# Performance work log

Measured on AMD Instinct MI355X. Metric: run time of the kernel, lower is better.

## Reference

```python
import math
import jax, jax.numpy as jnp
from jax import lax
import numpy as np

D_MODEL = 1024
BATCH = 32
SEQ = 256
DEPTH = 2
DEC_BATCH = 4
DEC_SEQ = 4096
PAST_LEN = 256

GRID_W = 64
HEAD_DIM = 64
A_HEADS = 8
A_KV_HEADS = 2
A_GROUP = A_HEADS // A_KV_HEADS
B_HEADS = 4
WINDOW = 128
BLOCK = 128
N_BAND = -(-WINDOW // BLOCK)
ROPE_BASE = 10000.0
ATT_SIZES = [A_HEADS * HEAD_DIM, A_KV_HEADS * HEAD_DIM, A_KV_HEADS * HEAD_DIM,
             B_HEADS * 2 * HEAD_DIM, B_HEADS * 2 * HEAD_DIM, B_HEADS * 2 * HEAD_DIM]
ATT_IN = sum(ATT_SIZES)
ATT_OUT = A_HEADS * HEAD_DIM + B_HEADS * 2 * HEAD_DIM
D_RNN = 1280
RNN_BLOCKS = 10
RNN_BW = D_RNN // RNN_BLOCKS
CONV_W = 4
CONV_LEFT = (CONV_W - 1) // 2
RGLRU_C = 8.0
D_FF = 4 * D_MODEL
N_ATT = (DEPTH + 1) // 2
N_REC = DEPTH // 2
EPS = 1e-6
SCALE = HEAD_DIM ** -0.5
NEG = -1e30


F32 = jnp.float32


def rmsnorm(x, g):
    xf = x.astype(F32)
    y = xf * lax.rsqrt(jnp.mean(xf * xf, axis=-1, keepdims=True) + EPS)
    return (y * g.astype(F32)).astype(x.dtype)


def ada_mod(cvec, w, b):
    m = jax.nn.silu(cvec) @ w + b
    return jnp.split(m[:, None, :], 6, axis=-1)


def modulate(h, shift, scale):
    return h * (1.0 + scale) + shift


def axial_rope_tables(n_tokens):
    rows = n_tokens // GRID_W
    r, cl = jnp.meshgrid(jnp.arange(rows, dtype=F32), jnp.arange(GRID_W, dtype=F32), indexing='ij')
    quarter = HEAD_DIM // 4
    inv = ROPE_BASE ** (-jnp.arange(quarter, dtype=F32) / quarter)
    ang = jnp.stack([r.reshape(-1)[:, None] * inv, cl.reshape(-1)[:, None] * inv], axis=1)
    return jnp.cos(ang)[:, None], jnp.sin(ang)[:, None]


def apply_rope(x, cos, sin):
    B, T, H, _ = x.shape
    xf = x.astype(F32).reshape(B, T, H, 2, 2, HEAD_DIM // 4)
    x1, x2 = xf[..., 0, :], xf[..., 1, :]
    out = jnp.stack([x1 * cos - x2 * sin, x1 * sin + x2 * cos], axis=-2)
    return out.reshape(B, T, H, HEAD_DIM).astype(x.dtype)


def rope_pairs(x, cos, sin):
    B, T, H, E = x.shape
    return apply_rope(x.reshape(B, T, 2 * H, HEAD_DIM), cos, sin).reshape(B, T, H, E)


def att_project(h, w_in):
    B, T, _ = h.shape
    idx = np.cumsum(ATT_SIZES)[:-1].tolist()
    qa, ka, va, qb, kb, vb = jnp.split(h @ w_in, idx, axis=-1)
    return (qa.reshape(B, T, A_HEADS, HEAD_DIM), ka.reshape(B, T, A_KV_HEADS, HEAD_DIM),
            va.reshape(B, T, A_KV_HEADS, HEAD_DIM), qb.reshape(B, T, B_HEADS, 2 * HEAD_DIM),
            kb.reshape(B, T, B_HEADS, 2 * HEAD_DIM), vb.reshape(B, T, B_HEADS, 2 * HEAD_DIM))


def sink_attention_dense(q, k, v, sink):
    B, Q, H, d = q.shape
    nq = Q // BLOCK
    qb = jnp.moveaxis(q.reshape(B, nq, BLOCK, A_KV_HEADS, A_GROUP, d), 1, 0)
    sink_l = sink.reshape(A_KV_HEADS, A_GROUP).astype(F32)

    def one(qi):
        s = jnp.einsum('bqkgd,bskd->bkgqs', qi, k).astype(F32) * SCALE
        sk = jnp.broadcast_to(sink_l[None, :, :, None, None], s.shape[:-1] + (1,))
        p = jax.nn.softmax(jnp.concatenate([s, sk], axis=-1), axis=-1)[..., :-1]
        return jnp.einsum('bkgqs,bskd->bqkgd', p.astype(v.dtype), v)

    o = lax.map(one, qb)
    return jnp.moveaxis(o, 0, 1).reshape(B, Q, H, d)


def banded_sink_attention(q, k, v, kc, vc, sink):
    B, T, H, d = q.shape
    nb = T // BLOCK
    L = kc.shape[1]
    qb = q.reshape(B, nb, BLOCK, A_KV_HEADS, A_GROUP, d)

    def band(t):
        tp = jnp.pad(t, ((0, 0), (N_BAND * BLOCK, N_BAND * BLOCK), (0, 0), (0, 0)))
        tp = tp.reshape(B, nb + 2 * N_BAND, BLOCK, A_KV_HEADS, d)
        return jnp.concatenate([tp[:, j:j + nb] for j in range(2 * N_BAND + 1)], axis=2)

    kb, vb = band(k), band(v)
    S = (2 * N_BAND + 1) * BLOCK
    start = jnp.arange(nb)[:, None] * BLOCK
    qpos = start + jnp.arange(BLOCK)[None]
    kpos = start + jnp.arange(S)[None] - N_BAND * BLOCK
    mask = ((jnp.abs(qpos[:, :, None] - kpos[:, None, :]) <= WINDOW)
            & (kpos[:, None, :] >= 0) & (kpos[:, None, :] < T))
    s_band = jnp.einsum('bnqkgd,bnskd->bnkgqs', qb, kb).astype(F32) * SCALE
    s_band = jnp.where(mask[None, :, None, None], s_band, NEG)
    s_ctx = jnp.einsum('bnqkgd,bskd->bnkgqs', qb, kc).astype(F32) * SCALE
    sk = jnp.broadcast_to(sink.reshape(A_KV_HEADS, A_GROUP).astype(F32)[None, None, :, :, None, None],
                          s_ctx.shape[:-1] + (1,))
    p = jax.nn.softmax(jnp.concatenate([s_ctx, s_band, sk], axis=-1), axis=-1)
    p_ctx = p[..., :L].astype(v.dtype)
    p_band = p[..., L:L + S].astype(v.dtype)
    o = (jnp.einsum('bnkgqs,bskd->bnqkgd', p_ctx, vc)
         + jnp.einsum('bnkgqs,bnskd->bnqkgd', p_band, vb))
    return o.reshape(B, T, H, d)


def diff_lambda(lam_qk, lambda_init):
    lq = lam_qk.astype(F32)
    return jnp.exp(jnp.sum(lq[0] * lq[1])) - jnp.exp(jnp.sum(lq[2] * lq[3])) + lambda_init


def diff_attention(q, k, v, lam):
    B, Q, H, E = q.shape
    d = E // 2
    k1, k2 = k[..., :d], k[..., d:]
    nq = Q // BLOCK
    qb = jnp.moveaxis(q.reshape(B, nq, BLOCK, H, E), 1, 0)

    def one(qi):
        s1 = jnp.einsum('bqhd,bshd->bhqs', qi[..., :d], k1).astype(F32) * SCALE
        s2 = jnp.einsum('bqhd,bshd->bhqs', qi[..., d:], k2).astype(F32) * SCALE
        w = jax.nn.softmax(s1, axis=-1) - lam * jax.nn.softmax(s2, axis=-1)
        return jnp.einsum('bhqs,bshe->bqhe', w.astype(v.dtype), v)

    o = lax.map(one, qb)
    return jnp.moveaxis(o, 0, 1).reshape(B, Q, H, E)


def att_merge(oa, ob, subln, lambda_init, w_out):
    B, T = oa.shape[:2]
    ob = rmsnorm(ob, subln) * (1.0 - lambda_init)
    return jnp.concatenate([oa.reshape(B, T, -1), ob.reshape(B, T, -1)], axis=-1) @ w_out


def att_mixer_context(h, w_in, w_out, sink, lam_qk, subln, lambda_init):
    qa, ka, va, qb, kb, vb = att_project(h, w_in)
    oa = sink_attention_dense(qa, ka, va, sink)
    ob = diff_attention(qb, kb, vb, diff_lambda(lam_qk, lambda_init))
    return att_merge(oa, ob, subln, lambda_init, w_out), (ka, va, kb, vb)


def att_mixer_latent(h, ck_a, cv_a, ck_b, cv_b, w_in, w_out, sink, lam_qk, subln, lambda_init):
    cos, sin = axial_rope_tables(h.shape[1])
    qa, ka, va, qb, kb, vb = att_project(h, w_in)
    qa, ka = apply_rope(qa, cos, sin), apply_rope(ka, cos, sin)
    qb, kb = rope_pairs(qb, cos, sin), rope_pairs(kb, cos, sin)
    oa = banded_sink_attention(qa, ka, va, ck_a.astype(ka.dtype), cv_a.astype(va.dtype), sink)
    k_all = jnp.concatenate([ck_b.astype(kb.dtype), kb], axis=1)
    v_all = jnp.concatenate([cv_b.astype(vb.dtype), vb], axis=1)
    ob = diff_attention(qb, k_all, v_all, diff_lambda(lam_qk, lambda_init))
    return att_merge(oa, ob, subln, lambda_init, w_out)


def centred_dwconv(x, w, b):
    T = x.shape[1]
    xp = jnp.pad(x, ((0, 0), (CONV_LEFT, CONV_W - 1 - CONV_LEFT), (0, 0)))
    y = b + xp[:, 0:T] * w[0]
    for j in range(1, CONV_W):
        y = y + xp[:, j:j + T] * w[j]
    return y


def block_diag(x, w, b):
    B, T, _ = x.shape
    return jnp.einsum('btnc,ncd->btnd', x.reshape(B, T, RNN_BLOCKS, RNN_BW), w).reshape(B, T, D_RNN) + b


def rglru_scan(x, w_a, b_a, w_x, b_x, lam, h0, reverse):
    r = jax.nn.sigmoid(block_diag(x, w_a, b_a).astype(F32))
    i = jax.nn.sigmoid(block_diag(x, w_x, b_x).astype(F32))
    log_a = -RGLRU_C * r * jax.nn.softplus(-lam.astype(F32))
    a = jnp.exp(log_a)
    u = jnp.sqrt(-jnp.expm1(2.0 * log_a)) * (i * x.astype(F32))

    def step(hc, au):
        hc = au[0] * hc + au[1]
        return hc, hc

    hT, hs = lax.scan(step, h0.astype(F32), (jnp.moveaxis(a, 1, 0), jnp.moveaxis(u, 1, 0)), reverse=reverse)
    return jnp.moveaxis(hs, 0, 1), hT


def rec_mixer(h, h0_f, h0_b, w_in, conv_w, conv_b, w_a, b_a, w_x, b_x, lam, w_out):
    gate, xr = jnp.split(h @ w_in, 2, axis=-1)
    xr = centred_dwconv(xr, conv_w, conv_b)
    hf, sf = rglru_scan(xr, w_a[0], b_a[0], w_x[0], b_x[0], lam[0], h0_f, False)
    hb, sb = rglru_scan(xr, w_a[1], b_a[1], w_x[1], b_x[1], lam[1], h0_b, True)
    y = (hf + hb).astype(h.dtype) * jax.nn.gelu(gate)
    return y @ w_out, sf, sb


def sq_relu_mlp(h, w1, w2):
    return jnp.square(jax.nn.relu(h @ w1)) @ w2


def setup_inputs(seed: int = 0) -> dict:
    key = jax.random.key(seed)
    ks = jax.random.split(key, 32)

    def nrm(k, shape, scale=1.0):
        return jax.random.normal(k, shape, F32) * scale

    a0 = jax.random.uniform(ks[29], (N_REC, 2, D_RNN), F32, minval=0.9, maxval=0.999)
    a1 = a0 ** (1.0 / RGLRU_C)
    return {
        'x_prompt': nrm(ks[0], (BATCH, SEQ, D_MODEL)),
        'x_sample': nrm(ks[1], (DEC_BATCH, DEC_SEQ, D_MODEL)),
        'cache_a_k': nrm(ks[2], (DEC_BATCH, N_ATT, PAST_LEN, A_KV_HEADS, HEAD_DIM)),
        'cache_a_v': nrm(ks[3], (DEC_BATCH, N_ATT, PAST_LEN, A_KV_HEADS, HEAD_DIM)),
        'cache_b_k': nrm(ks[4], (DEC_BATCH, N_ATT, PAST_LEN, B_HEADS, 2 * HEAD_DIM)),
        'cache_b_v': nrm(ks[5], (DEC_BATCH, N_ATT, PAST_LEN, B_HEADS, 2 * HEAD_DIM)),
        'state_fwd': nrm(ks[6], (DEC_BATCH, N_REC, D_RNN), 0.5),
        'state_bwd': nrm(ks[7], (DEC_BATCH, N_REC, D_RNN), 0.5),
        'c': nrm(ks[8], (DEC_BATCH, D_MODEL)),
        'c_ctx': nrm(ks[9], (D_MODEL,)),
        'norm1': 1.0 + nrm(ks[10], (DEPTH, D_MODEL), 0.02),
        'norm2': 1.0 + nrm(ks[11], (DEPTH, D_MODEL), 0.02),
        'w_ada': nrm(ks[12], (DEPTH, D_MODEL, 6 * D_MODEL), 0.5 * D_MODEL ** -0.5),
        'b_ada': nrm(ks[13], (DEPTH, 6 * D_MODEL), 0.02),
        'w_mlp1': nrm(ks[14], (DEPTH, D_MODEL, D_FF), D_MODEL ** -0.5),
        'w_mlp2': nrm(ks[15], (DEPTH, D_FF, D_MODEL), D_FF ** -0.5),
        'att_w_in': nrm(ks[16], (N_ATT, D_MODEL, ATT_IN), D_MODEL ** -0.5),
        'att_w_out': nrm(ks[17], (N_ATT, ATT_OUT, D_MODEL), ATT_OUT ** -0.5),
# ... rest of the reference not shown
```

## Files before the change

### kernel.hip

```cpp
#include <hip/hip_runtime.h>
#include <cstdio>
#include <cstdint>
#include <cmath>
namespace pg8 {
#define PG8_LAS __attribute__((address_space(3)))
typedef unsigned short bf16_t;
typedef short bf16x8 __attribute__((ext_vector_type(8)));
typedef float f32x4 __attribute__((ext_vector_type(4)));
typedef unsigned u32x4 __attribute__((ext_vector_type(4)));
constexpr int BM = 256, BK = 64, HALF = 128, HTB = HALF * BK * 2  , STAGE_BYTES = 8 * HTB, NXCD = 8, WGM = 8;

__host__ __device__ __forceinline__ int lds_byte(int r, int c) { const int st = (r >> 4) * 2 + (c >> 5), rr = r & 15, cc = c & 31, ob = rr * 64 + cc * 2; return st * 1024 + (ob ^ (((ob >> 9) & 1) << 5)); }
__host__ __device__ __forceinline__ void stage_rc(int b, int& R, int& C) { const int st = b / 1024, sb = b % 1024, swz = sb ^ (((sb >> 9) & 1) << 5); R = (st >> 1) * 16 + swz / 64; C = (st & 1) * 32 + (swz % 64) / 2; }
__host__ __device__ __forceinline__ int perm32(int rho) { const int n = rho >> 4, i = rho & 15; return 8 * (i >> 2) + 4 * n + (i & 3); }

struct Unit { int pm, pn; };
struct Gemm { const bf16_t* A; const bf16_t* Bt; int M, N, K; };

struct StaticOrder {
    int nM, nN, nwg, G, c;
    __host__ __device__ void init(int M, int N, int G_, int c_, int bmr = BM) { nM = M / bmr; nN = N / BM; nwg = nM * nN; G = G_; c = c_; }
    __host__ __device__ bool next(int i, Unit& u) const {
        const long L = (long)i * G + c; if (L >= nwg) return false;
        int wgid = (int)L; { const int q = nwg / NXCD, r = nwg % NXCD, xcd = wgid % NXCD, off = wgid / NXCD; wgid = (xcd < r ? xcd * (q + 1) : r * (q + 1) + (xcd - r) * q) + off; }
        const int nig = WGM * nN, gid = wgid / nig, fm = gid * WGM, gsz = (nM - fm) < WGM ? (nM - fm) : WGM;
        u.pm = fm + ((wgid % nig) % gsz); u.pn = (wgid % nig) / gsz; return true;
    }
    __device__ __forceinline__ void a_ready(const Unit&) const {}
    __device__ __forceinline__ void done(const Unit&) const {}
};

__device__ __forceinline__ unsigned cvt_pk_bf16(float lo, float hi) { unsigned r; asm volatile("v_cvt_pk_bf16_f32 %0, %1, %2" : "=v"(r) : "v"(lo), "v"(hi)); return r; }
typedef float f32x2 __attribute__((ext_vector_type(2)));
typedef unsigned u32x2 __attribute__((ext_vector_type(2)));
constexpr int T_CTX = 8192, QKV_LD = 2304;
struct EpiInProj {
    static constexpr bool PERM = true, AFTER_DRAIN = false;
    bf16_t* QKV; float* out; const f32x2* rope;
    template <int MR> __device__ __forceinline__ void operator()(const f32x4 (&acc)[2][2][MR][2], const Unit& u, int wr, int wc, int fr, int fq) const {
        constexpr int HRr = MR * 32, BMR = 2 * HRr, WRO = HRr / 2;
        const bool hi_half = fq >= 2;
#pragma unroll
        for (int bj = 0; bj < 2; ++bj) {
            const int colbase = u.pn * BM + bj * HALF + wc * 32;
            const bool rope_col = (colbase < 640 || (colbase >= 768 && colbase < 1792));
            long ooff = -1; int ow = 0, cs = 0;
            if (colbase >= 512 && colbase < 640) { ooff = 25165824; ow = 128; cs = 512; }
            else if (colbase >= 640 && colbase < 768) { ooff = 26214400; ow = 128; cs = 640; }
            else if (colbase >= 1280 && colbase < 1792) { ooff = 27262976; ow = 512; cs = 1280; }
            else if (colbase >= 1792) { ooff = 31457280; ow = 512; cs = 1792; }
#pragma unroll
            for (int ai = 0; ai < 2; ++ai)
#pragma unroll
                for (int m = 0; m < MR; ++m) {
                    const int rowg = u.pm * BMR + ai * HRr + wr * WRO + m * 16;
                    const bool lat = rowg >= T_CTX;
                    const int row = rowg + fr;
                    f32x4 v[2] = {acc[ai][bj][m][0], acc[ai][bj][m][1]};
                    if (rope_col && lat) {
                        const int t = (row - T_CTX) & 4095;
                        const int pos = (wc & 1) ? (t & 63) : (t >> 6);
                        const f32x4* rp = (const f32x4*)(rope + pos * 16 + 8 * (fq & 1));
#pragma unroll
                        for (int n = 0; n < 2; ++n) {
                            const f32x4 c01 = rp[2 * n], c23 = rp[2 * n + 1];
                            const float cs_[4] = {c01[0], c01[2], c23[0], c23[2]}, sn_[4] = {c01[1], c01[3], c23[1], c23[3]};
#pragma unroll
                            for (int e = 0; e < 4; ++e) {
                                const float p = __shfl_xor(v[n][e], 32);
                                v[n][e] = hi_half ? (p * sn_[e] + v[n][e] * cs_[e]) : (v[n][e] * cs_[e] - p * sn_[e]);
                            }
                        }
                    }
                    bf16_t* qp = QKV + (size_t)row * QKV_LD + colbase + 8 * fq;
                    u32x4 w; w.x = cvt_pk_bf16(v[0][0], v[0][1]); w.y = cvt_pk_bf16(v[0][2], v[0][3]); w.z = cvt_pk_bf16(v[1][0], v[1][1]); w.w = cvt_pk_bf16(v[1][2], v[1][3]);
                    *(u32x4*)qp = w;
                    if (ooff >= 0 && !lat) { float* op = out + ooff + (size_t)row * ow + (colbase - cs) + 8 * fq; *(f32x4*)op = v[0]; *(f32x4*)(op + 4) = v[1]; }
                }
        }
    }
};
constexpr int X_SPLIT = 16384;
template <bool IN_F32>
struct EpiRes {
    static constexpr bool PERM = true, AFTER_DRAIN = false;
    const float* xin_ctx; const float* xin_lat; bf16_t* XA; bf16_t* XB; const float* gate; int row0;
    template <int MR> __device__ __forceinline__ void operator()(const f32x4 (&acc)[2][2][MR][2], const Unit& u, int wr, int wc, int fr, int fq) const {
        constexpr int HRr = MR * 32, BMR = 2 * HRr, WRO = HRr / 2;
        const int rowt = row0 + u.pm * BMR;
#pragma unroll
        for (int ai = 0; ai < 2; ++ai)
#pragma unroll
            for (int m = 0; m < MR; ++m) {
                const int rowg = rowt + ai * HRr + wr * WRO + m * 16;
                const int midx = rowg < T_CTX ? 4 : ((rowg - T_CTX) >> 12);
                const float* g = gate + (size_t)midx * 6144;
                bf16_t* xr = (rowg < X_SPLIT ? XA + (size_t)rowg * 1024 : XB + (size_t)(rowg - X_SPLIT) * 1024) + (size_t)fr * 1024;
                const float* xf = (rowg < T_CTX ? xin_ctx : xin_lat - (size_t)T_CTX * 1024) + (size_t)(rowg + fr) * 1024;
#pragma unroll
                for (int bj = 0; bj < 2; ++bj) {
                    const int col = u.pn * BM + bj * HALF + wc * 32 + 8 * fq;
                    const f32x4 gv0 = *(const f32x4*)(g + col), gv1 = *(const f32x4*)(g + col + 4);
                    f32x4 x0, x1;
                    if (IN_F32) { x0 = *(const f32x4*)(xf + col); x1 = *(const f32x4*)(xf + col + 4); }
                    else { const u32x4 w = *(const u32x4*)(xr + col);
                        x0[0] = __builtin_bit_cast(float, w.x << 16); x0[1] = __builtin_bit_cast(float, w.x & 0xffff0000u); x0[2] = __builtin_bit_cast(float, w.y << 16); x0[3] = __builtin_bit_cast(float, w.y & 0xffff0000u);
                        x1[0] = __builtin_bit_cast(float, w.z << 16); x1[1] = __builtin_bit_cast(float, w.z & 0xffff0000u); x1[2] = __builtin_bit_cast(float, w.w << 16); x1[3] = __builtin_bit_cast(float, w.w & 0xffff0000u); }
                    x0 = x0 + gv0 * acc[ai][bj][m][0]; x1 = x1 + gv1 * acc[ai][bj][m][1];
                    u32x4 o; o.x = cvt_pk_bf16(x0[0], x0[1]); o.y = cvt_pk_bf16(x0[2], x0[3]); o.z = cvt_pk_bf16(x1[0], x1[1]); o.w = cvt_pk_bf16(x1[2], x1[3]);
                    *(u32x4*)(xr + col) = o;
                }
            }
    }
};
#define HID_WRITE_THROUGH 1
struct EpiSqRelu {
    static constexpr bool PERM = true, AFTER_DRAIN = false;
    bf16_t* O; int ldc;
    template <int MR> __device__ __forceinline__ void operator()(const f32x4 (&acc)[2][2][MR][2], const Unit& u, int wr, int wc, int fr, int fq) const {
        constexpr int HRr = MR * 32, BMR = 2 * HRr, WRO = HRr / 2;
#ifdef HID_WRITE_THROUGH
        const __amdgpu_buffer_rsrc_t rsrc = __builtin_amdgcn_make_buffer_rsrc((void*)O, 0, 0x7fffffff, 0x00020000);
#endif
#pragma unroll
        for (int ai = 0; ai < 2; ++ai)
#pragma unroll
            for (int m = 0; m < MR; ++m) {
                const size_t eoff = (size_t)(u.pm * BMR + ai * HRr + wr * WRO + m * 16 + fr) * ldc + u.pn * BM + wc * 32 + 8 * fq;
                bf16_t* rowp = O + eoff;
#pragma unroll
                for (int bj = 0; bj < 2; ++bj) {
                    f32x4 v0 = acc[ai][bj][m][0], v1 = acc[ai][bj][m][1];
#pragma unroll
                    for (int e = 0; e < 4; ++e) { const float a = fmaxf(v0[e], 0.f), b = fmaxf(v1[e], 0.f); v0[e] = a * a; v1[e] = b * b; }
                    u32x4 w; w.x = cvt_pk_bf16(v0[0], v0[1]); w.y = cvt_pk_bf16(v0[2], v0[3]); w.z = cvt_pk_bf16(v1[0], v1[1]); w.w = cvt_pk_bf16(v1[2], v1[3]);
#ifdef HID_WRITE_THROUGH
                    __builtin_amdgcn_raw_buffer_store_b128(w, rsrc, (unsigned)((eoff + bj * HALF) * 2), 0, 16);
#else
                    *(u32x4*)(rowp + bj * HALF) = w;
#endif
                }
            }
    }
};
__device__ __forceinline__ float gelu_tanh(float x) {
    const float u2 = 1.5957691216057308f * (x + 0.044715f * x * x * x);
    return x * __builtin_amdgcn_rcpf(1.0f + __builtin_amdgcn_exp2f(-1.4426950408889634f * u2));
}
struct EpiRecIn {
    static constexpr bool PERM = true, AFTER_DRAIN = false;
    bf16_t* GG; bf16_t* XR; bf16_t* HALO;
    template <int MR> __device__ __forceinline__ void operator()(const f32x4 (&acc)[2][2][MR][2], const Unit& u, int wr, int wc, int fr, int fq) const {
        constexpr int HRr = MR * 32, BMR = 2 * HRr, WRO = HRr / 2;
        const bool isg = u.pn < 5;
        bf16_t* base = isg ? GG : XR; const int colt = (isg ? u.pn : u.pn - 5) * BM;
#pragma unroll
        for (int ai = 0; ai < 2; ++ai)
#pragma unroll
            for (int m = 0; m < MR; ++m) {
                const int row = u.pm * BMR + ai * HRr + wr * WRO + m * 16 + fr;
                bf16_t* rowp = base + (size_t)row * 1280 + colt + wc * 32 + 8 * fq;
                const int rl = row & 63; const bool halo = !isg && (rl == 63 || rl <= 1);
                bf16_t* hp = HALO + ((size_t)(row >> 6) * 3 + (rl == 63 ? 0 : rl + 1)) * 1280 + colt + wc * 32 + 8 * fq;
#pragma unroll
                for (int bj = 0; bj < 2; ++bj) {
                    f32x4 v0 = acc[ai][bj][m][0], v1 = acc[ai][bj][m][1];
                    if (isg) {
#pragma unroll
                        for (int e = 0; e < 4; ++e) { v0[e] = gelu_tanh(v0[e]); v1[e] = gelu_tanh(v1[e]); }
                    }
                    u32x4 w; w.x = cvt_pk_bf16(v0[0], v0[1]); w.y = cvt_pk_bf16(v0[2], v0[3]); w.z = cvt_pk_bf16(v1[0], v1[1]); w.w = cvt_pk_bf16(v1[2], v1[3]);
                    *(u32x4*)(rowp + bj * HALF) = w;
                    if (halo) *(u32x4*)(hp + bj * HALF) = w;
                }
            }
    }
};
template <class Epi, class Sched, bool ALIGN_EPI = false, bool SP2 = false, int HR = 128>
__device__ __forceinline__ void gemm_phase(PG8_LAS unsigned char* lds, const Gemm g, const Sched& S, const Epi& E) {
    int tid_ = threadIdx.x; asm volatile("" : "+v"(tid_));
    const int tid = tid_, wid = __builtin_amdgcn_readfirstlane(tid >> 6), lane = tid & 63, wr = wid >> 2, wc = wid & 3, fr = lane & 15, fq = lane >> 4;
    constexpr int MR = HR / 32;
    const int K = g.K, nt = K / BK;
    unsigned voffA[2], voffB[2];
#pragma unroll
    for (int i = 0; i < 2; ++i) { int R, C; stage_rc(tid * 16 + i * 8192, R, C); const int Rb = Epi::PERM ? ((R & ~31) + perm32(R & 31)) : R;
        voffA[i] = (unsigned)(R * K + C) * 2u; voffB[i] = (unsigned)(Rb * K + C) * 2u; }
    const size_t kstep = (size_t)(BK * 2);
    const size_t hstep = (size_t)HALF * K * 2;
    const size_t tstep = 2 * hstep;
    const size_t hstepA = (size_t)HR * K * 2, tstepA = 2 * hstepA;
    const unsigned ldsw = (unsigned)wid * 1024u;
    const int aoff = lds_byte(wr * (HR / 2) + fr, fq * 8), boff = lds_byte(wc * 32 + fr, fq * 8);
// ... 325 lines not shown
            v2u w; w.x = pk2(o[0], o[1]); w.y = pk2(o[2], o[3]);
            *(v2u*)(H + (size_t)m * DM + c) = w;
        }
    }
}
constexpr int X_SPLIT = 16384;
__device__ __forceinline__ const bf16* xrow_bf(const bf16* XA, const bf16* XB, int m) { return m < X_SPLIT ? XA + (size_t)m * DM : XB + (size_t)(m - X_SPLIT) * DM; }
__device__ __forceinline__ void unpack16(const v4u a, const v4u b, float (&v)[16]) {
    const unsigned w[8] = {a.x, a.y, a.z, a.w, b.x, b.y, b.z, b.w};
#pragma unroll
    for (int e = 0; e < 8; ++e) { v[2 * e] = bflo(w[e]); v[2 * e + 1] = bfhi(w[e]); }
}
__device__ __forceinline__ void norm_mod_pass_bf(Frame& F, const bf16* XA, const bf16* XB, const float* g, const float* mod  , int shift_off, int scale_off, bf16* H) {
    const int gw = F.vcu * NWAVES + F.wave, NGW = F.G * NWAVES;
    for (int m = gw; m < T_ALL; m += NGW) {
        const v4u* xp = (const v4u*)(xrow_bf(XA, XB, m) + F.lane * 8);
        const int midx = m < T_CTX ? 4 : ((m - T_CTX) >> 12);
        const float* mv = mod + (size_t)midx * 6144;
        float v[16]; unpack16(xp[0], xp[64], v);
        float s = 0.f;
#pragma unroll
        for (int e = 0; e < 16; ++e) s += v[e] * v[e];
        const float rstd = 1.0f / sqrtf(wave_sum(s) * (1.0f / DM) + EPSN);
        unsigned ow[8];
#pragma unroll
        for (int q = 0; q < 4; ++q) {
            const int c = 8 * F.lane + (q >> 1) * 512 + (q & 1) * 4;
            const f32x4 gg = *(const f32x4*)(g + c), sc = *(const f32x4*)(mv + scale_off + c), sh = *(const f32x4*)(mv + shift_off + c);
            const float o0 = (v[4 * q] * rstd) * gg[0] * (sc[0] + 1.0f) + sh[0], o1 = (v[4 * q + 1] * rstd) * gg[1] * (sc[1] + 1.0f) + sh[1];
            const float o2 = (v[4 * q + 2] * rstd) * gg[2] * (sc[2] + 1.0f) + sh[2], o3 = (v[4 * q + 3] * rstd) * gg[3] * (sc[3] + 1.0f) + sh[3];
            ow[2 * q] = pk2(o0, o1); ow[2 * q + 1] = pk2(o2, o3);
        }
        v4u* hp = (v4u*)(H + (size_t)m * DM + 8 * F.lane);
        v4u a, b2; a.x = ow[0]; a.y = ow[1]; a.z = ow[2]; a.w = ow[3]; b2.x = ow[4]; b2.y = ow[5]; b2.z = ow[6]; b2.w = ow[7];
        hp[0] = a; hp[64] = b2;
    }
}
__device__ __forceinline__ void final_norm_pass(Frame& F, const bf16* XA, const bf16* XB, float* Y, const float* g, int m_lo, int m_hi) {
    const int gw = F.vcu * NWAVES + F.wave, NGW = F.G * NWAVES;
    for (int m = m_lo + gw; m < m_hi; m += NGW) {
        const v4u* xp = (const v4u*)(xrow_bf(XA, XB, m) + F.lane * 8);
        float v[16]; unpack16(xp[0], xp[64], v);
        float s = 0.f;
#pragma unroll
        for (int e = 0; e < 16; ++e) s += v[e] * v[e];
        const float rstd = 1.0f / sqrtf(wave_sum(s) * (1.0f / DM) + EPSN);
#pragma unroll
        for (int q = 0; q < 4; ++q) { const int c = 8 * F.lane + (q >> 1) * 512 + (q & 1) * 4; const f32x4 gg = *(const f32x4*)(g + c);
            f32x4 o; o[0] = v[4 * q] * rstd * gg[0]; o[1] = v[4 * q + 1] * rstd * gg[1]; o[2] = v[4 * q + 2] * rstd * gg[2]; o[3] = v[4 * q + 3] * rstd * gg[3];
            *(f32x4*)(Y + (size_t)m * DM + c) = o; }
    }
}

constexpr int AT_K0 = 0, AT_K1 = 9216;
constexpr int AT_V0 = 18432, AT_V1 = 38912;
constexpr int AT_WS = 59392;
constexpr int AT_O1 = 61440;
static_assert(AT_O1 + 65536 <= MISC_OFF, "attention LDS map");
__device__ __forceinline__ int crow(int r, int hi) { return (r & 3) + 8 * (r >> 2) + 4 * hi; }
__device__ __forceinline__ unsigned cvtpk_s(float lo, float hi) { typedef __bf16 bf16x2_t __attribute__((ext_vector_type(2))); f32x2 v = {lo, hi}; bf16x2_t b = __builtin_convertvector(v, bf16x2_t); return __builtin_bit_cast(unsigned, b); }
__device__ __forceinline__ s16x4 vtr(const LAS unsigned char* p) { typedef short v4i16_t __attribute__((ext_vector_type(4))); return __builtin_bit_cast(s16x4, __builtin_amdgcn_ds_read_tr16_b64_v4i16((LAS v4i16_t*)p)); }

struct AttnSrc {
    const bf16* K0; const bf16* V0; int ld0, n0;
    const bf16* K1; const bf16* V1; int ld1, t_lo, t_hi;
};
template <int DV, bool WINDOW>
__device__ __forceinline__ void attn_pass(Frame& F, const bf16* Q, int ldq, const AttnSrc& S, int qpos0, float m_init, float l_init, f32x16 (&o)[DV / 32], float& m_out, float& l_out) {
    constexpr int RSV = DV == 128 ? 320 : 192, NVL = DV / 64;
    LAS unsigned char* lds = F.lds;
    const int tid = F.tid, lane = F.lane, wid = F.wave, r32 = lane & 31, hi = lane >> 5;
    LAS float* wsf = (LAS float*)(lds + AT_WS) + wid * 64;
    bf16x8 qr[4];
    { const bf16* qp = Q + (size_t)(wid * 32 + r32) * ldq + hi * 8;
#pragma unroll
      for (int d0 = 0; d0 < 4; ++d0) qr[d0] = *(const bf16x8*)(qp + d0 * 16); }
#pragma unroll
    for (int d = 0; d < DV / 32; ++d) o[d] = f32x16{};
    float m = m_init, l = l_init;
    const int nt = S.n0 + (S.t_hi - S.t_lo);
    v4u kreg, vreg[NVL];
    const int krow = tid >> 3, kch = tid & 7;
#define AT_ISSUE(it_) do { const int it__ = (it_); const bf16* Kp; const bf16* Vp; int ld; \
        if (it__ < S.n0) { Kp = S.K0 + (size_t)(it__ * 64) * S.ld0; Vp = S.V0 + (size_t)(it__ * 64) * S.ld0; ld = S.ld0; } \
        else { const int t = S.t_lo + it__ - S.n0; Kp = S.K1 + (size_t)(t * 64) * S.ld1; Vp = S.V1 + (size_t)(t * 64) * S.ld1; ld = S.ld1; } \
        kreg = *(const v4u*)(Kp + (size_t)krow * ld + kch * 8); \
        if (DV == 128) { _Pragma("unroll") for (int i = 0; i < NVL; ++i) { const int idx = tid + 512 * i; vreg[i] = *(const v4u*)(Vp + (size_t)(idx >> 4) * ld + (idx & 15) * 8); } } \
        else vreg[0] = *(const v4u*)(Vp + (size_t)krow * ld + kch * 8); } while (0)
#define AT_COMMIT(buf_) do { const int kb_ = (buf_) ? AT_K1 : AT_K0, vb_ = (buf_) ? AT_V1 : AT_V0; \
        *(LAS v4u*)(lds + kb_ + krow * 144 + kch * 16) = kreg; \
        if (DV == 128) { _Pragma("unroll") for (int i = 0; i < NVL; ++i) { const int idx = tid + 512 * i; *(LAS v4u*)(lds + vb_ + (idx >> 4) * RSV + (idx & 15) * 16) = vreg[i]; } } \
        else *(LAS v4u*)(lds + vb_ + krow * RSV + kch * 16) = vreg[0]; } while (0)
    const int koff = r32 * 144 + hi * 16;
    const int voff = (4 * hi + ((lane & 15) >> 2)) * RSV + ((lane >> 4) & 1) * 32 + (lane & 3) * 8;
    const int qw0 = qpos0 + 32 * wid;
    __syncthreads();
    AT_ISSUE(0); AT_COMMIT(0);
    if (nt > 1) AT_ISSUE(1);
#pragma unroll 1
    for (int it = 0; it < nt; ++it) {
        __syncthreads();
        const LAS unsigned char* kbase = lds + ((it & 1) ? AT_K1 : AT_K0) + koff;
        const LAS unsigned char* vbase = lds + ((it & 1) ? AT_V1 : AT_V0) + voff;
        bool skip = false, need_mask = false;
        int kp0 = 0;
        if (WINDOW && it >= S.n0) {
            kp0 = (S.t_lo + it - S.n0) * 64;
            skip = (kp0 + 63 < qw0 - 128 || kp0 > qw0 + 31 + 128);
            need_mask = !(kp0 >= qw0 + 31 - 128 && kp0 + 63 <= qw0 + 128);
        }
        if (!skip) {
            f32x16 p0 = f32x16{}, p1 = f32x16{};
            __builtin_amdgcn_s_setprio(1);
#pragma unroll
            for (int d0 = 0; d0 < 4; ++d0) {
                const bf16x8 k0 = *(const LAS bf16x8*)(kbase + d0 * 32);
                const bf16x8 k1 = *(const LAS bf16x8*)(kbase + 32 * 144 + d0 * 32);
                p0 = __builtin_amdgcn_mfma_f32_32x32x16_bf16(k0, qr[d0], p0, 0, 0, 0);
                p1 = __builtin_amdgcn_mfma_f32_32x32x16_bf16(k1, qr[d0], p1, 0, 0, 0);
            }
            __builtin_amdgcn_s_setprio(0);
            if (WINDOW && need_mask) {
                const int q = qw0 + r32;
#pragma unroll
                for (int r = 0; r < 16; ++r) { const int kv = kp0 + crow(r, hi); int d0 = q - kv; d0 = d0 < 0 ? -d0 : d0; int d1 = q - kv - 32; d1 = d1 < 0 ? -d1 : d1;
                    if (d0 > 128) p0[r] = -1e30f; if (d1 > 128) p1[r] = -1e30f; }
            }
            float rm = fmaxf(p0[0], p1[0]);
#pragma unroll
            for (int r = 1; r < 16; ++r) rm = fmaxf(fmaxf(rm, p0[r]), p1[r]);
            rm = fmaxf(rm, __shfl_xor(rm, 32));
            const float m_new = fmaxf(m, rm);
            if (__any(m_new > m)) {
                const float alpha = __builtin_amdgcn_exp2f((m - m_new) * SM_C);
                l *= alpha;
                if (hi == 0) wsf[r32] = alpha;
                asm volatile("s_waitcnt lgkmcnt(0)" ::: "memory");
#pragma unroll
                for (int r = 0; r < 16; ++r) { const float a = wsf[crow(r, hi)];
#pragma unroll
                    for (int d = 0; d < DV / 32; ++d) o[d][r] *= a; }
                m = m_new;
            }
            const float mc = -m * SM_C;
            float ps = 0.f;
            bf16x8 pa[4];
#define AT_ECHUNK(P_, B_, c_) do { v4u w_; \
                _Pragma("unroll") for (int j = 0; j < 4; ++j) { const float e0 = __builtin_amdgcn_exp2f(__builtin_fmaf(P_[(B_) + 2 * j], SM_C, mc)), e1 = __builtin_amdgcn_exp2f(__builtin_fmaf(P_[(B_) + 2 * j + 1], SM_C, mc)); \
                    ps += e0 + e1; w_[j] = cvtpk_s(e0, e1); } \
                pa[c_] = __builtin_bit_cast(bf16x8, w_); } while (0)
#define AT_PVSTEP(s_) do { _Pragma("unroll") for (int d = 0; d < DV / 32; ++d) { \
                const s16x4 lo = vtr(vbase + (16 * (s_)) * RSV + d * 64); const s16x4 hh = vtr(vbase + (16 * (s_) + 8) * RSV + d * 64); \
                const bf16x8 vf = (bf16x8){lo[0], lo[1], lo[2], lo[3], hh[0], hh[1], hh[2], hh[3]}; \
                o[d] = __builtin_amdgcn_mfma_f32_32x32x16_bf16(pa[s_], vf, o[d], 0, 0, 0); } } while (0)
            AT_ECHUNK(p0, 0, 0);
            AT_ECHUNK(p0, 8, 1); AT_PVSTEP(0);
            AT_ECHUNK(p1, 0, 2); AT_PVSTEP(1);
            AT_ECHUNK(p1, 8, 3); AT_PVSTEP(2);
            AT_PVSTEP(3);
            l += ps;
#undef AT_ECHUNK
#undef AT_PVSTEP
        }
        if (it + 1 < nt) { AT_COMMIT((it + 1) & 1); if (it + 2 < nt) AT_ISSUE(it + 2); }
    }
#undef AT_ISSUE
#undef AT_COMMIT
    m_out = m; l_out = l;
}
__device__ __forceinline__ void row_recip(Frame& F, float l, float (&rli)[16]) {
    LAS float* wsf = (LAS float*)(F.lds + AT_WS) + F.wave * 64;
    const int r32 = F.lane & 31, hi = F.lane >> 5;
    l += __shfl_xor(l, 32);
    asm volatile("s_waitcnt lgkmcnt(0)" ::: "memory");
    if (hi == 0) wsf[r32] = 1.0f / l;
    asm volatile("s_waitcnt lgkmcnt(0)" ::: "memory");
#pragma unroll
    for (int r = 0; r < 16; ++r) rli[r] = wsf[crow(r, hi)];
    asm volatile("s_waitcnt lgkmcnt(0)" ::: "memory");
}
template <bool WINDOW>
__device__ __forceinline__ void attn_a_unit(Frame& F, const bf16* QKV, size_t row0, int h, const AttnSrc& S, int qpos0, float sink, bf16* OM) {
    f32x16 o[2]; float m, l;
    attn_pass<64, WINDOW>(F, QKV + row0 * QKV_LD + QA_OFF + h * 64, QKV_LD, S, qpos0, sink * 8.0f, (F.lane >> 5) == 0 ? 1.0f : 0.0f, o, m, l);
    float rli[16]; row_recip(F, l, rli);
    const int r32 = F.lane & 31, hi = F.lane >> 5;
    bf16* op = OM + (row0 + F.wave * 32) * DM + h * 64 + r32;
#pragma unroll
    for (int r = 0; r < 16; ++r)
#pragma unroll
        for (int d = 0; d < 2; ++d) op[(size_t)crow(r, hi) * DM + d * 32] = (bf16)f2bf(o[d][r] * rli[r]);
}
__device__ __forceinline__ void attn_b_unit(Frame& F, const bf16* QKV, size_t row0, int h, AttnSrc S, float lam, const float* subln, bf16* OM) {
    f32x16 o[4]; float m, l; float rli[16];
    const bf16* K0 = S.K0; const bf16* K1 = S.K1;
    const int r32 = F.lane & 31, hi = F.lane >> 5;
    LAS unsigned* o1s = (LAS unsigned*)(F.lds + AT_O1) + F.wave * 2048 + F.lane;
    attn_pass<128, false>(F, QKV + row0 * QKV_LD + QB_OFF + h * 128, QKV_LD, S, 0, -1e30f, 0.f, o, m, l);
    row_recip(F, l, rli);
#pragma unroll
    for (int d = 0; d < 4; ++d)
#pragma unroll
        for (int r = 0; r < 8; ++r) o1s[(d * 8 + r) * 64] = cvtpk_s(o[d][2 * r] * rli[2 * r], o[d][2 * r + 1] * rli[2 * r + 1]);
    S.K0 = K0 + 64; S.K1 = K1 + 64;
    attn_pass<128, false>(F, QKV + row0 * QKV_LD + QB_OFF + h * 128 + 64, QKV_LD, S, 0, -1e30f, 0.f, o, m, l);
    row_recip(F, l, rli);
    float ss[16];
#pragma unroll
    for (int r = 0; r < 16; ++r) { float s = 0.f;
#pragma unroll
        for (int d = 0; d < 4; ++d) { const unsigned w = o1s[(d * 8 + (r >> 1)) * 64]; const float o1 = (r & 1) ? bfhi(w) : bflo(w); const float v = o1 - lam * (o[d][r] * rli[r]); o[d][r] = v; s += v * v; }
        ss[r] = s; }
#pragma unroll
    for (int r = 0; r < 16; ++r) { float s = ss[r];
#pragma unroll
        for (int x = 1; x < 32; x <<= 1) s += __shfl_xor(s, x);
        ss[r] = 0.8f / sqrtf(s * (1.0f / 128.0f) + EPSN); }
    float gs[4];
#pragma unroll
    for (int d = 0; d < 4; ++d) gs[d] = subln[d * 32 + r32];
    bf16* op = OM + (row0 + F.wave * 32) * DM + 512 + h * 128 + r32;
#pragma unroll
    for (int r = 0; r < 16; ++r)
#pragma unroll
        for (int d = 0; d < 4; ++d) op[(size_t)crow(r, hi) * DM + d * 32] = (bf16)f2bf(o[d][r] * ss[r] * gs[d]);
}
__device__ __forceinline__ void attention_phase(Frame& F) {
    const bf16* QKV = WSP(bf16, WS_BIG); bf16* OM = WSP(bf16, WS_H);
    const float lam = WSP(float, WS_LAM)[0];
    const float* sinkp = F.in[IN_SINK]; const float* subln = F.in[IN_SUBLN];
    for (int u = F.vcu; u < 256; u += F.G) {
        const int b = u >> 6, h = (u >> 4) & 3, qb = u & 15;
        const size_t seq0 = T_CTX + (size_t)b * LAT_SEQ;
        AttnSrc S; S.K0 = WSP(bf16, WS_CBK) + (size_t)b * 256 * 512 + h * 128; S.V0 = WSP(bf16, WS_CBV) + (size_t)b * 256 * 512 + h * 128; S.ld0 = 512; S.n0 = 4;
        S.K1 = QKV + seq0 * QKV_LD + KB_OFF + h * 128; S.V1 = QKV + seq0 * QKV_LD + VB_OFF + h * 128; S.ld1 = QKV_LD; S.t_lo = 0; S.t_hi = 64;
        attn_b_unit(F, QKV, seq0 + qb * 256, h, S, lam, subln, OM);
    }
    for (int u = F.vcu; u < 512; u += F.G) {
        const int b = u >> 7, h = (u >> 4) & 7, qb = u & 15, kvh = h >> 2;
        const size_t seq0 = T_CTX + (size_t)b * LAT_SEQ;
        AttnSrc S; S.K0 = WSP(bf16, WS_CAK) + (size_t)b * 256 * 128 + kvh * 64; S.V0 = WSP(bf16, WS_CAV) + (size_t)b * 256 * 128 + kvh * 64; S.ld0 = 128; S.n0 = 4;
        S.K1 = QKV + seq0 * QKV_LD + KA_OFF + kvh * 64; S.V1 = QKV + seq0 * QKV_LD + VA_OFF + kvh * 64; S.ld1 = QKV_LD;
        S.t_lo = 4 * qb - 2 < 0 ? 0 : 4 * qb - 2; S.t_hi = 4 * qb + 6 > 64 ? 64 : 4 * qb + 6;
        attn_a_unit<true>(F, QKV, seq0 + qb * 256, h, S, qb * 256, sinkp[h], OM);
    }
    for (int u = F.vcu; u < 256; u += F.G) {
        const int b = u >> 3, h = u & 7, kvh = h >> 2;
        const size_t seq0 = (size_t)b * CTX_SEQ;
        AttnSrc S; S.K0 = nullptr; S.V0 = nullptr; S.ld0 = 0; S.n0 = 0;
        S.K1 = QKV + seq0 * QKV_LD + KA_OFF + kvh * 64; S.V1 = QKV + seq0 * QKV_LD + VA_OFF + kvh * 64; S.ld1 = QKV_LD; S.t_lo = 0; S.t_hi = 4;
        attn_a_unit<false>(F, QKV, seq0, h, S, 0, sinkp[h], OM);
    }
    for (int u = F.vcu; u < 128; u += F.G) {
        const int b = u >> 2, h = u & 3;
        const size_t seq0 = (size_t)b * CTX_SEQ;
        AttnSrc S; S.K0 = nullptr; S.V0 = nullptr; S.ld0 = 0; S.n0 = 0;
        S.K1 = QKV + seq0 * QKV_LD + KB_OFF + h * 128; S.V1 = QKV + seq0 * QKV_LD + VB_OFF + h * 128; S.ld1 = QKV_LD; S.t_lo = 0; S.t_hi = 4;
        attn_b_unit(F, QKV, seq0, h, S, lam, subln, OM);
// ... 14 lines not shown
#ifndef DUP_CONV
#define DUP_CONV 1
#endif
constexpr int SCAN_UNITS = 3840;
__device__ __forceinline__ void scan_pass(Frame& F) {
    LAS unsigned char* lds = F.lds;
    const int tid = F.tid, lane = F.lane, wid = F.wave, r32 = lane & 31, hi = lane >> 5;
    bf16* XR = WSP(bf16, WS_BIG) + (size_t)T_ALL * DRNN; bf16* GG = WSP(bf16, WS_BIG); bf16* ABG = (bf16*)F.out;
    const bf16* HALO = WSP(bf16, WS_BIG + 136 * MiB);
    f32x2* SUM = WSP(f32x2, WS_H);
    const int wdir = wid >> 2, cb = wid & 3, chl = cb * 32 + r32;
    const int tk = tid >> 3, cg = tid & 7;
    LAS float* CW = (LAS float*)(lds + SC_CW);
    const int per = (SCAN_UNITS + F.G - 1) / F.G, u_lo = F.vcu * per, u_hi = (u_lo + per) < SCAN_UNITS ? (u_lo + per) : SCAN_UNITS;
    int n_cur = -1;
    v4u xr[8];
    bf16x8 wa[8], wx[8]; float ba = 0.f, bx = 0.f, sp8 = 0.f;
#define SC_DECODE(u_) const int n = (u_) / 384, cidx = (u_) % 384; const bool isctx = cidx < 128; const int b = isctx ? (cidx >> 2) : ((cidx - 128) >> 6); const int c = isctx ? (cidx & 3) : ((cidx - 128) & 63); \
        const size_t seq0 = isctx ? (size_t)b * CTX_SEQ : (size_t)T_CTX + (size_t)b * LAT_SEQ; const int seq_len = isctx ? CTX_SEQ : LAT_SEQ, t0 = c * 64;
#define SC_LOADX(u_) do { SC_DECODE(u_) (void)b; (void)seq_len; \
        _Pragma("unroll") for (int j = 0; j < 4; ++j) { const int tl = tk - 1 + j; \
            const bf16* src = tl < 0 ? HALO + (size_t)((cidx > 0 ? cidx - 1 : 0) * 3 + 0) * DRNN : (tl >= 64 ? HALO + (size_t)((cidx < 383 ? cidx + 1 : 383) * 3 + 1 + (tl - 64)) * DRNN : XR + (seq0 + t0 + tl) * DRNN); \
            const v4u* p = (const v4u*)(src + n * 128 + cg * 8); xr[2 * j] = p[0]; xr[2 * j + 1] = p[8]; } } while (0)
    if (u_lo < u_hi) SC_LOADX(u_lo);
#pragma unroll 1
    for (int u = u_lo; u < u_hi; ++u) {
        SC_DECODE(u)
        (void)b;
        if (n != n_cur) {
            __syncthreads();
            for (int i = tid; i < 640; i += NTHREADS) CW[i] = i < 512 ? F.in[IN_RCONVW][(i >> 7) * DRNN + n * 128 + (i & 127)] : F.in[IN_RCONVB][n * 128 + (i & 127)];
            n_cur = n;
            { const bf16* wap = WSP(bf16, WS_WG) + (size_t)((0 * 2 + wdir) * 10 + n) * 16384 + (size_t)chl * 128 + hi * 8;
              const bf16* wxp = WSP(bf16, WS_WG) + (size_t)((1 * 2 + wdir) * 10 + n) * 16384 + (size_t)chl * 128 + hi * 8;
#pragma unroll
              for (int ks = 0; ks < 8; ++ks) { wa[ks] = *(const bf16x8*)(wap + ks * 16); wx[ks] = *(const bf16x8*)(wxp + ks * 16); } }
            ba = F.in[IN_RBA][wdir * DRNN + n * 128 + chl] * -1.4426950408889634f; bx = F.in[IN_RBX][wdir * DRNN + n * 128 + chl] * -1.4426950408889634f;
            { const float lamv = F.in[IN_RLAM][wdir * DRNN + n * 128 + chl]; sp8 = -8.0f * (lamv > 20.f ? __expf(-lamv) : log1pf(__expf(-lamv))); }
            __syncthreads();
        }
        { float a[16];
#pragma unroll
          for (int e = 0; e < 16; ++e) a[e] = CW[512 + (e >> 3) * 64 + cg * 8 + (e & 7)];
#pragma unroll
          for (int j = 0; j < 4; ++j) { const int t = t0 + tk - 1 + j; const float msk = (t >= 0 && t < seq_len) ? 1.0f : 0.0f;
              const unsigned w[8] = {xr[2 * j].x, xr[2 * j].y, xr[2 * j].z, xr[2 * j].w, xr[2 * j + 1].x, xr[2 * j + 1].y, xr[2 * j + 1].z, xr[2 * j + 1].w};
#pragma unroll
              for (int e = 0; e < 8; ++e) { const int c0 = (e >> 2) * 64 + cg * 8 + 2 * (e & 3); a[2 * e] += (CW[j * 128 + c0] * msk) * bflo(w[e]); a[2 * e + 1] += (CW[j * 128 + c0 + 1] * msk) * bfhi(w[e]); } }
          v4u o0, o1; o0.x = pk2(a[0], a[1]); o0.y = pk2(a[2], a[3]); o0.z = pk2(a[4], a[5]); o0.w = pk2(a[6], a[7]); o1.x = pk2(a[8], a[9]); o1.y = pk2(a[10], a[11]); o1.z = pk2(a[12], a[13]); o1.w = pk2(a[14], a[15]);
          LAS v4u* xp = (LAS v4u*)(lds + SC_XC + tk * 272 + cg * 16); xp[0] = o0; xp[8] = o1; }
        __syncthreads();
        if (u + 1 < u_hi) SC_LOADX(u + 1);
        { LAS f32x2* AU = (LAS f32x2*)(lds + (wdir ? SC_AUB : SC_AUF));
#pragma unroll
          for (int rb = 0; rb < 2; ++rb) {
            f32x16 ra = f32x16{}, ia = f32x16{};
            { const LAS unsigned char* ap = lds + SC_XC + (rb * 32 + r32) * 272 + hi * 16;
#pragma unroll
              for (int ks = 0; ks < 8; ++ks) { const bf16x8 af = *(const LAS bf16x8*)(ap + ks * 32);
                  ra = __builtin_amdgcn_mfma_f32_32x32x16_bf16(af, wa[ks], ra, 0, 0, 0);
                  ia = __builtin_amdgcn_mfma_f32_32x32x16_bf16(af, wx[ks], ia, 0, 0, 0); } }
#pragma unroll
            for (int r = 0; r < 16; ++r) {
                const int row = rb * 32 + crow(r, hi);
                const float rr = __builtin_amdgcn_rcpf(1.0f + __builtin_amdgcn_exp2f(ra[r] * -1.4426950408889634f + ba));
                const float ii = __builtin_amdgcn_rcpf(1.0f + __builtin_amdgcn_exp2f(ia[r] * -1.4426950408889634f + bx));
                const float x = sp8 * rr;
                const float em = -x * (1.0f + x * (0.5f + x * (0.16666667f + x * (0.041666668f + x * 0.0083333338f))));
                const float av = 1.0f - em;
                const float om = __builtin_fmaf(em, av, em);
                const float xv = bf2f(*(const LAS unsigned short*)(lds + SC_XC + row * 272 + chl * 2));
                AU[row * 128 + chl] = (f32x2){av, __builtin_amdgcn_sqrtf(om) * ii * xv};
            }
          } }
        __syncthreads();
        if (tid >= 256) {
            const int sch = tid & 127, sd = (tid >> 7) & 1;
            LAS f32x2* AU = (LAS f32x2*)(lds + (sd ? SC_AUB : SC_AUF)) + sch;
            float h = 0.f, pprod = 1.0f;
#pragma unroll 1
            for (int s0 = 0; s0 < 64; s0 += 8) {
                f32x2 au[8];
#pragma unroll
                for (int j = 0; j < 8; ++j) { const int row = sd == 0 ? s0 + j : 63 - s0 - j; au[j] = AU[row * 128]; }
#pragma unroll
                for (int j = 0; j < 8; ++j) { const int row = sd == 0 ? s0 + j : 63 - s0 - j; h = au[j].x * h + au[j].y; pprod *= au[j].x; AU[row * 128] = (f32x2){h, pprod}; }
            }
            SUM[(size_t)cidx * 2 * DRNN + sd * DRNN + n * 128 + sch] = (f32x2){pprod, h};
        }
        __syncthreads();
        {
            const LAS f32x4* hfp = (const LAS f32x4*)(lds + SC_AUF) + lane; const LAS f32x4* hbp = (const LAS f32x4*)(lds + SC_AUB) + lane;
            const size_t eoff = (seq0 + t0 + wid * 8) * DRNN + n * 128;
            unsigned* gp = (unsigned*)(GG + eoff) + lane; unsigned* fp = (unsigned*)(XR + eoff) + lane; unsigned* bp = (unsigned*)(ABG + eoff) + lane;
            unsigned gw[8];
#pragma unroll
            for (int i = 0; i < 8; ++i) gw[i] = gp[(size_t)i * (DRNN / 2)];
#pragma unroll
            for (int i = 0; i < 8; ++i) {
                const f32x4 hf = hfp[(wid * 8 + i) * 64], hb = hbp[(wid * 8 + i) * 64];
                const float g0 = bflo(gw[i]), g1 = bfhi(gw[i]);
                gp[(size_t)i * (DRNN / 2)] = pk2((hf[0] + hb[0]) * g0, (hf[2] + hb[2]) * g1);
                fp[(size_t)i * (DRNN / 2)] = pk2(hf[1] * g0, hf[3] * g1);
                bp[(size_t)i * (DRNN / 2)] = pk2(hb[1] * g0, hb[3] * g1);
            }
        }
        __syncthreads();
// ... 160 lines not shown
```

Measured before the change: 1.888 ms.

## Fold softmax scale into Q projection and use lazy-rescale online softmax

Q columns are pre-multiplied by the softmax scale times log2(e) in the in-projection epilogue, so attention scores come out of the MFMA already in exp2 units. The running max is seeded into the MFMA accumulator, and the output is rescaled only when a score exceeds a threshold, which removes most per-tile FMAs and rescale branches. The squared-ReLU epilogue drops its buffer-store write-through path for plain stores, and one RG-LRU loop is no longer unrolled. The lazy-max threshold adds some risk of exp2 overflow or lost precision when scores are large.

```diff
diff --git a/kernel.hip b/kernel.hip
--- a/kernel.hip
+++ b/kernel.hip
@@ -34,6 +34,7 @@
 typedef float f32x2 __attribute__((ext_vector_type(2)));
 typedef unsigned u32x2 __attribute__((ext_vector_type(2)));
 constexpr int T_CTX = 8192, QKV_LD = 2304;
+constexpr float QSCALE = 0.125f * 1.4426950408889634f;
 struct EpiInProj {
     static constexpr bool PERM = true, AFTER_DRAIN = false;
     bf16_t* QKV; float* out; const f32x2* rope;
@@ -44,6 +45,7 @@
         for (int bj = 0; bj < 2; ++bj) {
             const int colbase = u.pn * BM + bj * HALF + wc * 32;
             const bool rope_col = (colbase < 640 || (colbase >= 768 && colbase < 1792));
+            const bool q_col = (colbase < 512 || (colbase >= 768 && colbase < 1280));
             long ooff = -1; int ow = 0, cs = 0;
             if (colbase >= 512 && colbase < 640) { ooff = 25165824; ow = 128; cs = 512; }
             else if (colbase >= 640 && colbase < 768) { ooff = 26214400; ow = 128; cs = 640; }
@@ -72,6 +74,7 @@
                             }
                         }
                     }
+                    if (q_col) { v[0] = v[0] * QSCALE; v[1] = v[1] * QSCALE; }
                     bf16_t* qp = QKV + (size_t)row * QKV_LD + colbase + 8 * fq;
                     u32x4 w; w.x = cvt_pk_bf16(v[0][0], v[0][1]); w.y = cvt_pk_bf16(v[0][2], v[0][3]); w.z = cvt_pk_bf16(v[1][0], v[1][1]); w.w = cvt_pk_bf16(v[1][2], v[1][3]);
                     *(u32x4*)qp = w;
@@ -113,32 +116,23 @@
             }
     }
 };
-#define HID_WRITE_THROUGH 1
 struct EpiSqRelu {
     static constexpr bool PERM = true, AFTER_DRAIN = false;
     bf16_t* O; int ldc;
     template <int MR> __device__ __forceinline__ void operator()(const f32x4 (&acc)[2][2][MR][2], const Unit& u, int wr, int wc, int fr, int fq) const {
         constexpr int HRr = MR * 32, BMR = 2 * HRr, WRO = HRr / 2;
-#ifdef HID_WRITE_THROUGH
-        const __amdgpu_buffer_rsrc_t rsrc = __builtin_amdgcn_make_buffer_rsrc((void*)O, 0, 0x7fffffff, 0x00020000);
-#endif
 #pragma unroll
         for (int ai = 0; ai < 2; ++ai)
 #pragma unroll
             for (int m = 0; m < MR; ++m) {
-                const size_t eoff = (size_t)(u.pm * BMR + ai * HRr + wr * WRO + m * 16 + fr) * ldc + u.pn * BM + wc * 32 + 8 * fq;
-                bf16_t* rowp = O + eoff;
+                bf16_t* rowp = O + (size_t)(u.pm * BMR + ai * HRr + wr * WRO + m * 16 + fr) * ldc + u.pn * BM + wc * 32 + 8 * fq;
 #pragma unroll
                 for (int bj = 0; bj < 2; ++bj) {
                     f32x4 v0 = acc[ai][bj][m][0], v1 = acc[ai][bj][m][1];
 #pragma unroll
                     for (int e = 0; e < 4; ++e) { const float a = fmaxf(v0[e], 0.f), b = fmaxf(v1[e], 0.f); v0[e] = a * a; v1[e] = b * b; }
                     u32x4 w; w.x = cvt_pk_bf16(v0[0], v0[1]); w.y = cvt_pk_bf16(v0[2], v0[3]); w.z = cvt_pk_bf16(v1[0], v1[1]); w.w = cvt_pk_bf16(v1[2], v1[3]);
-#ifdef HID_WRITE_THROUGH
-                    __builtin_amdgcn_raw_buffer_store_b128(w, rsrc, (unsigned)((eoff + bj * HALF) * 2), 0, 16);
-#else
                     *(u32x4*)(rowp + bj * HALF) = w;
-#endif
                 }
             }
     }
@@ -570,6 +564,7 @@
     }
 }
 
+constexpr float ATT_THR = 8.0f;
 constexpr int AT_K0 = 0, AT_K1 = 9216;
 constexpr int AT_V0 = 18432, AT_V1 = 38912;
 constexpr int AT_WS = 59392;
@@ -584,7 +579,7 @@
     const bf16* K1; const bf16* V1; int ld1, t_lo, t_hi;
 };
 template <int DV, bool WINDOW>
-__device__ __forceinline__ void attn_pass(Frame& F, const bf16* Q, int ldq, const AttnSrc& S, int qpos0, float m_init, float l_init, f32x16 (&o)[DV / 32], float& m_out, float& l_out) {
+__device__ __forceinline__ void attn_pass(Frame& F, const bf16* Q, int ldq, const AttnSrc& S, int qpos0, float m_init, float l_init, bool start_exact, f32x16 (&o)[DV / 32], float& m_out, float& l_out) {
     constexpr int RSV = DV == 128 ? 320 : 192, NVL = DV / 64;
     LAS unsigned char* lds = F.lds;
     const int tid = F.tid, lane = F.lane, wid = F.wave, r32 = lane & 31, hi = lane >> 5;
@@ -596,6 +591,9 @@
 #pragma unroll
     for (int d = 0; d < DV / 32; ++d) o[d] = f32x16{};
     float m = m_init, l = l_init;
+    f32x16 negm;
+#pragma unroll
+    for (int r = 0; r < 16; ++r) negm[r] = -m_init;
     const int nt = S.n0 + (S.t_hi - S.t_lo);
     v4u kreg, vreg[NVL];
     const int krow = tid >> 3, kch = tid & 7;
@@ -628,14 +626,14 @@
             need_mask = !(kp0 >= qw0 + 31 - 128 && kp0 + 63 <= qw0 + 128);
         }
         if (!skip) {
-            f32x16 p0 = f32x16{}, p1 = f32x16{};
+            f32x16 p0, p1;
             __builtin_amdgcn_s_setprio(1);
 #pragma unroll
             for (int d0 = 0; d0 < 4; ++d0) {
                 const bf16x8 k0 = *(const LAS bf16x8*)(kbase + d0 * 32);
                 const bf16x8 k1 = *(const LAS bf16x8*)(kbase + 32 * 144 + d0 * 32);
-                p0 = __builtin_amdgcn_mfma_f32_32x32x16_bf16(k0, qr[d0], p0, 0, 0, 0);
-                p1 = __builtin_amdgcn_mfma_f32_32x32x16_bf16(k1, qr[d0], p1, 0, 0, 0);
+                if (d0 == 0) { p0 = __builtin_amdgcn_mfma_f32_32x32x16_bf16(k0, qr[0], negm, 0, 0, 0); p1 = __builtin_amdgcn_mfma_f32_32x32x16_bf16(k1, qr[0], negm, 0, 0, 0); }
+                else { p0 = __builtin_amdgcn_mfma_f32_32x32x16_bf16(k0, qr[d0], p0, 0, 0, 0); p1 = __builtin_amdgcn_mfma_f32_32x32x16_bf16(k1, qr[d0], p1, 0, 0, 0); }
             }
             __builtin_amdgcn_s_setprio(0);
             if (WINDOW && need_mask) {
@@ -648,9 +646,13 @@
 #pragma unroll
             for (int r = 1; r < 16; ++r) rm = fmaxf(fmaxf(rm, p0[r]), p1[r]);
             rm = fmaxf(rm, __shfl_xor(rm, 32));
-            const float m_new = fmaxf(m, rm);
-            if (__any(m_new > m)) {
-                const float alpha = __builtin_amdgcn_exp2f((m - m_new) * SM_C);
+            const bool exact = start_exact && it == 0;
+            if (exact || __any(rm > ATT_THR)) {
+                const float dl = exact ? rm : fmaxf(rm, 0.f);
+                m += dl;
+#pragma unroll
+                for (int r = 0; r < 16; ++r) { p0[r] -= dl; p1[r] -= dl; negm[r] = -m; }
+                const float alpha = exact ? 1.0f : __builtin_amdgcn_exp2f(-dl);
                 l *= alpha;
                 if (hi == 0) wsf[r32] = alpha;
                 asm volatile("s_waitcnt lgkmcnt(0)" ::: "memory");
@@ -658,13 +660,11 @@
                 for (int r = 0; r < 16; ++r) { const float a = wsf[crow(r, hi)];
 #pragma unroll
                     for (int d = 0; d < DV / 32; ++d) o[d][r] *= a; }
-                m = m_new;
             }
-            const float mc = -m * SM_C;
             float ps = 0.f;
             bf16x8 pa[4];
 #define AT_ECHUNK(P_, B_, c_) do { v4u w_; \
-                _Pragma("unroll") for (int j = 0; j < 4; ++j) { const float e0 = __builtin_amdgcn_exp2f(__builtin_fmaf(P_[(B_) + 2 * j], SM_C, mc)), e1 = __builtin_amdgcn_exp2f(__builtin_fmaf(P_[(B_) + 2 * j + 1], SM_C, mc)); \
+                _Pragma("unroll") for (int j = 0; j < 4; ++j) { const float e0 = __builtin_amdgcn_exp2f(P_[(B_) + 2 * j]), e1 = __builtin_amdgcn_exp2f(P_[(B_) + 2 * j + 1]); \
                     ps += e0 + e1; w_[j] = cvtpk_s(e0, e1); } \
                 pa[c_] = __builtin_bit_cast(bf16x8, w_); } while (0)
 #define AT_PVSTEP(s_) do { _Pragma("unroll") for (int d = 0; d < DV / 32; ++d) { \
@@ -700,7 +700,7 @@
 template <bool WINDOW>
 __device__ __forceinline__ void attn_a_unit(Frame& F, const bf16* QKV, size_t row0, int h, const AttnSrc& S, int qpos0, float sink, bf16* OM) {
     f32x16 o[2]; float m, l;
-    attn_pass<64, WINDOW>(F, QKV + row0 * QKV_LD + QA_OFF + h * 64, QKV_LD, S, qpos0, sink * 8.0f, (F.lane >> 5) == 0 ? 1.0f : 0.0f, o, m, l);
+    attn_pass<64, WINDOW>(F, QKV + row0 * QKV_LD + QA_OFF + h * 64, QKV_LD, S, qpos0, sink * 1.4426950408889634f, (F.lane >> 5) == 0 ? 1.0f : 0.0f, false, o, m, l);
     float rli[16]; row_recip(F, l, rli);
     const int r32 = F.lane & 31, hi = F.lane >> 5;
     bf16* op = OM + (row0 + F.wave * 32) * DM + h * 64 + r32;
@@ -714,14 +714,14 @@
     const bf16* K0 = S.K0; const bf16* K1 = S.K1;
     const int r32 = F.lane & 31, hi = F.lane >> 5;
     LAS unsigned* o1s = (LAS unsigned*)(F.lds + AT_O1) + F.wave * 2048 + F.lane;
-    attn_pass<128, false>(F, QKV + row0 * QKV_LD + QB_OFF + h * 128, QKV_LD, S, 0, -1e30f, 0.f, o, m, l);
+    attn_pass<128, false>(F, QKV + row0 * QKV_LD + QB_OFF + h * 128, QKV_LD, S, 0, 0.f, 0.f, true, o, m, l);
     row_recip(F, l, rli);
 #pragma unroll
     for (int d = 0; d < 4; ++d)
 #pragma unroll
         for (int r = 0; r < 8; ++r) o1s[(d * 8 + r) * 64] = cvtpk_s(o[d][2 * r] * rli[2 * r], o[d][2 * r + 1] * rli[2 * r + 1]);
     S.K0 = K0 + 64; S.K1 = K1 + 64;
-    attn_pass<128, false>(F, QKV + row0 * QKV_LD + QB_OFF + h * 128 + 64, QKV_LD, S, 0, -1e30f, 0.f, o, m, l);
+    attn_pass<128, false>(F, QKV + row0 * QKV_LD + QB_OFF + h * 128 + 64, QKV_LD, S, 0, 0.f, 0.f, true, o, m, l);
     row_recip(F, l, rli);
     float ss[16];
 #pragma unroll
@@ -842,7 +842,7 @@
         __syncthreads();
         if (u + 1 < u_hi) SC_LOADX(u + 1);
         { LAS f32x2* AU = (LAS f32x2*)(lds + (wdir ? SC_AUB : SC_AUF));
-#pragma unroll
+#pragma unroll 1
           for (int rb = 0; rb < 2; ++rb) {
             f32x16 ra = f32x16{}, ia = f32x16{};
             { const LAS unsigned char* ap = lds + SC_XC + (rb * 32 + r32) * 272 + hi * 16;
```

Measured after the change: 1.837 ms. 1.03x faster.
